# Optimization experiments

Hardware: AMD Instinct MI355X
Metric: run time of the kernel (lower is better)

## Reference

```python
import math
import jax, jax.numpy as jnp
from jax import lax

D_MODEL = 2048
BATCH = 4
SEQ = 4096
DEPTH = 1
DEC_BATCH = 8
DEC_SEQ = 64
PAST_LEN = 1024

CHUNK = 64
A_HEADS = 8
A_DK = 128
A_DV = 128
A_QK = A_HEADS * A_DK
A_WIDTH = A_HEADS * A_DV
B_HEADS = 8
B_DH = 64
B_DV = 2 * B_DH
B_QK = B_HEADS * 2 * B_DH
B_WIDTH = B_HEADS * B_DV
MIX_WIDTH = A_WIDTH + B_WIDTH
IN_SPLITS = [A_QK, 2 * A_QK, 2 * A_QK + A_WIDTH, 2 * A_QK + 2 * A_WIDTH,
             2 * A_QK + 2 * A_WIDTH + B_QK, 2 * A_QK + 2 * A_WIDTH + 2 * B_QK]
IN_COLS = 2 * A_QK + 2 * A_WIDTH + 2 * B_QK + B_WIDTH
Q_BLOCK = 128
PEER_HEADS = 8
N_KEYS = 128
N_EXPERTS = N_KEYS * N_KEYS
PEER_TOPK = 16
PEER_DQ = 256
PEER_DHALF = PEER_DQ // 2
TOKEN_BLOCK = 128
LN_EPS = 1e-5
RMS_EPS = 1e-5
DEEPNORM_ALPHA = (2.0 * DEPTH) ** 0.25
DEEPNORM_BETA = (8.0 * DEPTH) ** -0.25


def layer_norm(x, g, b):
    xf = x.astype(jnp.float32)
    mu = jnp.mean(xf, axis=-1, keepdims=True)
    var = jnp.mean(jnp.square(xf - mu), axis=-1, keepdims=True)
    return ((xf - mu) * lax.rsqrt(var + LN_EPS)).astype(x.dtype) * g + b


def rms_norm(x, g):
    xf = x.astype(jnp.float32)
    return (xf * lax.rsqrt(jnp.mean(xf * xf, axis=-1, keepdims=True) + RMS_EPS)) * g


def hgrn2_recurrence(q, k, log_f, v, s0):
    bsz, length, h, _ = q.shape
    dv = v.shape[-1]
    c = min(CHUNK, length)
    n = length // c

    def chunks(t):
        return jnp.moveaxis(t.astype(jnp.float32).reshape(bsz, n, c, h, t.shape[-1]), 1, 0)

    causal = jnp.tril(jnp.ones((c, c), dtype=bool))[None, :, :, None, None]

    def step(s, inp):
        qc, kc, lfc, vc = inp
        b = jnp.cumsum(lfc, axis=1)
        decay = jnp.exp(jnp.where(causal, b[:, :, None] - b[:, None, :], -jnp.inf))
        scores = jnp.einsum('bthk,bshk,btshk->bhts', qc, kc, decay)
        o = (jnp.einsum('bhts,bshv->bthv', scores, vc)
             + jnp.einsum('bthk,bhkv->bthv', qc * jnp.exp(b), s))
        b_end = b[:, -1]
        s_new = (jnp.exp(b_end)[..., None] * s
                 + jnp.einsum('bshk,bshv->bhkv', kc * jnp.exp(b_end[:, None] - b), vc))
        return s_new, o

    s_fin, o = lax.scan(step, s0.astype(jnp.float32),
                        (chunks(q), chunks(k), chunks(log_f), chunks(v)))
    return jnp.moveaxis(o, 0, 1).reshape(bsz, length, h, dv), s_fin


def diff_attend(q, k, v, qpos, kpos, lam):
    slopes = 2.0 ** (-8.0 * jnp.arange(1, B_HEADS + 1, dtype=jnp.float32) / B_HEADS)
    s = jnp.einsum('bthmd,bshmd->bhmts', q, k).astype(jnp.float32) * (B_DH ** -0.5)
    dist = jnp.abs(qpos[:, None] - kpos[None, :]).astype(jnp.float32)
    visible = (kpos[None, :] // CHUNK) <= (qpos[:, None] // CHUNK)
    bias = jnp.where(visible[None], -slopes[:, None, None] * dist[None], -jnp.inf)
    p = jax.nn.softmax(s + bias[None, :, None], axis=-1)
    w = p[:, :, 0] - lam * p[:, :, 1]
    return jnp.einsum('bhts,bshv->bthv', w.astype(v.dtype), v)


def diff_attention_prompt(q, k, v, lam):
    bsz, length = q.shape[0], q.shape[1]
    nq = length // Q_BLOCK
    qb = jnp.moveaxis(q.reshape(bsz, nq, Q_BLOCK, B_HEADS, 2, B_DH), 1, 0)
    kpos = jnp.arange(length)

    def block(args):
        qi, i = args
        qpos = i * Q_BLOCK + jnp.arange(Q_BLOCK)
        return diff_attend(qi, k, v, qpos, kpos, lam)

    out = lax.map(block, (qb, jnp.arange(nq)))
    return jnp.moveaxis(out, 0, 1).reshape(bsz, length, B_HEADS, B_DV)


def peer(x, wq, sub_keys, u, v):
    bsz, length, d = x.shape
    n = bsz * length
    pad = (-n) % TOKEN_BLOCK
    xb = jnp.pad(x.reshape(n, d), ((0, pad), (0, 0))).reshape(-1, TOKEN_BLOCK, d)

    def block(xt):
        q = (xt @ wq).reshape(TOKEN_BLOCK, PEER_HEADS, 2, PEER_DHALF)
        s = jnp.einsum('thcd,hckd->thck', q, sub_keys).astype(jnp.float32)
        sv, si = lax.top_k(s, PEER_TOPK)
        cand = (sv[:, :, 0, :, None] + sv[:, :, 1, None, :]).reshape(TOKEN_BLOCK, PEER_HEADS, -1)
        cid = (si[:, :, 0, :, None] * N_KEYS + si[:, :, 1, None, :]).reshape(TOKEN_BLOCK, PEER_HEADS, -1)
        cv, ci = lax.top_k(cand, PEER_TOPK)
        eidx = jnp.take_along_axis(cid, ci, axis=-1)
        g = jax.nn.softmax(cv, axis=-1)
        act = jax.nn.gelu(jnp.einsum('thkd,td->thk', u[eidx], xt).astype(jnp.float32), approximate=False)
        return jnp.einsum('thk,thkd->td', (g * act).astype(xt.dtype), v[eidx])

    y = lax.map(block, xb).reshape(-1, d)[:n]
    return y.reshape(bsz, length, d)


def trunk_layer(x, past_k, past_v, s0, lb, lam, lam_init, w_in, a_norm_g, b_norm_g, w_out,
                ln1_g, ln1_b, peer_wq, peer_sub_keys, peer_u, peer_v, ln2_g, ln2_b):
    bsz, length, _ = x.shape
    qa, fa, ia, ga, qb, kb, vb = jnp.split(jnp.einsum('bld,dc->blc', x, w_in), IN_SPLITS, axis=-1)

    f = lb + (1.0 - lb) * jax.nn.sigmoid(fa.astype(jnp.float32))
    a_heads = lambda t, dd: t.reshape(bsz, length, A_HEADS, dd)
    if s0 is None:
        s0 = jnp.zeros((bsz, A_HEADS, A_DK, A_DV), jnp.float32)
    o_a, s_new = hgrn2_recurrence(a_heads(qa, A_DK), a_heads(1.0 - f, A_DK),
                                  a_heads(jnp.log(f), A_DK), a_heads(ia, A_DV), s0)
    o_a = rms_norm(o_a, a_norm_g) * jax.nn.sigmoid(a_heads(ga, A_DV).astype(jnp.float32))

    q = qb.reshape(bsz, length, B_HEADS, 2, B_DH)
    k_new = kb.reshape(bsz, length, B_HEADS, 2 * B_DH)
    v_new = vb.reshape(bsz, length, B_HEADS, B_DV)
    if past_k is None:
        o_b = diff_attention_prompt(q, k_new.reshape(bsz, length, B_HEADS, 2, B_DH), v_new, lam)
    else:
        past = past_k.shape[1]
        k_all = jnp.concatenate([past_k.astype(k_new.dtype), k_new], axis=1)
        v_all = jnp.concatenate([past_v.astype(v_new.dtype), v_new], axis=1)
        qpos = past + jnp.arange(length)
        kpos = jnp.arange(past + length)
        o_b = diff_attend(q, k_all.reshape(bsz, past + length, B_HEADS, 2, B_DH), v_all, qpos, kpos, lam)
    o_b = rms_norm(o_b, b_norm_g) * (1.0 - lam_init)

    merged = jnp.concatenate([o_a.reshape(bsz, length, A_WIDTH),
                              o_b.reshape(bsz, length, B_WIDTH)], axis=-1).astype(x.dtype)
    x = layer_norm(DEEPNORM_ALPHA * x + merged @ w_out, ln1_g, ln1_b)
    x = layer_norm(DEEPNORM_ALPHA * x + peer(x, peer_wq, peer_sub_keys, peer_u, peer_v), ln2_g, ln2_b)
    return x, k_new, v_new, s_new


def setup_inputs(seed: int = 0) -> dict:
    key = jax.random.key(seed)
    ks = jax.random.split(key, 24)
    f32 = jnp.float32
    nrm = lambda k, shape, s: jax.random.normal(k, shape, f32) * s
    beta = DEEPNORM_BETA
    col_scale = jnp.concatenate([jnp.ones((2 * A_QK,), f32), jnp.full((A_WIDTH,), beta, f32),
                                 jnp.ones((A_WIDTH + 2 * B_QK,), f32), jnp.full((B_WIDTH,), beta, f32)])
    return {
        "x_prompt": nrm(ks[0], (BATCH, SEQ, D_MODEL), 1.0),
        "x_sample": nrm(ks[1], (DEC_BATCH, DEC_SEQ, D_MODEL), 1.0),
        "cache_k": nrm(ks[2], (DEPTH, DEC_BATCH, PAST_LEN, B_HEADS, 2 * B_DH), 1.0),
        "cache_v": nrm(ks[3], (DEPTH, DEC_BATCH, PAST_LEN, B_HEADS, B_DV), 0.5),
        "state_hgrn": nrm(ks[4], (DEPTH, DEC_BATCH, A_HEADS, A_DK, A_DV), 0.5),
        "w_in": nrm(ks[5], (DEPTH, D_MODEL, IN_COLS), D_MODEL ** -0.5) * col_scale,
        "hgrn_lb": nrm(ks[6], (DEPTH + 1, A_QK), 0.1),
        "hgrn_norm_g": 1.0 + nrm(ks[7], (DEPTH, A_DV), 0.02),
        "diff_lq1": nrm(ks[8], (DEPTH, B_DH), 0.1),
        "diff_lk1": nrm(ks[9], (DEPTH, B_DH), 0.1),
        "diff_lq2": nrm(ks[10], (DEPTH, B_DH), 0.1),
        "diff_lk2": nrm(ks[11], (DEPTH, B_DH), 0.1),
        "diff_norm_g": 1.0 + nrm(ks[12], (DEPTH, B_DV), 0.02),
        "w_out": nrm(ks[13], (DEPTH, MIX_WIDTH, D_MODEL), beta * MIX_WIDTH ** -0.5),
        "ln1_g": 1.0 + nrm(ks[14], (DEPTH, D_MODEL), 0.02),
        "ln1_b": nrm(ks[15], (DEPTH, D_MODEL), 0.02),
        "peer_wq": nrm(ks[16], (DEPTH, D_MODEL, PEER_HEADS * PEER_DQ), D_MODEL ** -0.5),
        "peer_sub_keys": nrm(ks[17], (DEPTH, PEER_HEADS, 2, N_KEYS, PEER_DHALF), PEER_DHALF ** -0.5),
        "peer_u": nrm(ks[18], (DEPTH, N_EXPERTS, D_MODEL), D_MODEL ** -0.5),
        "peer_v": nrm(ks[19], (DEPTH, N_EXPERTS, D_MODEL), beta * PEER_HEADS ** -0.5),
        "ln2_g": 1.0 + nrm(ks[20], (DEPTH, D_MODEL), 0.02),
        "ln2_b": nrm(ks[21], (DEPTH, D_MODEL), 0.02),
    }


def reference(x_prompt, x_sample, cache_k, cache_v, state_hgrn, w_in, hgrn_lb, hgrn_norm_g,
              diff_lq1, diff_lk1, diff_lq2, diff_lk2, diff_norm_g, w_out, ln1_g, ln1_b,
              peer_wq, peer_sub_keys, peer_u, peer_v, ln2_g, ln2_b):
    lower_bounds = jnp.cumsum(jax.nn.softmax(hgrn_lb.astype(jnp.float32), axis=0), axis=0)
    y_p, y_s = x_prompt, x_sample
    kp_l, vp_l, sp_l, ks_l, vs_l, ss_l = [], [], [], [], [], []
    for l in range(DEPTH):
        lam_init = 0.8 - 0.6 * math.exp(-0.3 * l)
        lam = (jnp.exp(jnp.sum(diff_lq1[l].astype(jnp.float32) * diff_lk1[l].astype(jnp.float32)))
               - jnp.exp(jnp.sum(diff_lq2[l].astype(jnp.float32) * diff_lk2[l].astype(jnp.float32)))
               + lam_init)
        shared = (lower_bounds[l], lam, lam_init, w_in[l], hgrn_norm_g[l], diff_norm_g[l], w_out[l],
                  ln1_g[l], ln1_b[l], peer_wq[l], peer_sub_keys[l], peer_u[l], peer_v[l], ln2_g[l], ln2_b[l])
        y_p, kp, vp, sp = trunk_layer(y_p, None, None, None, *shared)
        y_s, kn, vn, sn = trunk_layer(y_s, cache_k[l], cache_v[l], state_hgrn[l], *shared)
        kp_l.append(kp); vp_l.append(vp); sp_l.append(sp)
        ks_l.append(kn); vs_l.append(vn); ss_l.append(sn)
    return (y_p, y_s, jnp.stack(kp_l), jnp.stack(vp_l), jnp.stack(sp_l),
            jnp.stack(ks_l), jnp.stack(vs_l), jnp.stack(ss_l))
```

## Files before the change

kernel.hip:

```cpp
#include <hip/hip_runtime.h>
#include <hip/hip_cooperative_groups.h>
#include <stdint.h>
#include <cstdio>
namespace cg = cooperative_groups;

typedef unsigned short bf16_t;
typedef short bf16x8 __attribute__((ext_vector_type(8)));
typedef float f32x4 __attribute__((ext_vector_type(4)));
typedef unsigned u32x4 __attribute__((ext_vector_type(4)));
typedef unsigned u32x2 __attribute__((ext_vector_type(2)));

#define NTOK 16896
#define NPTOK 16384
#define LDS_BYTES 65536

#define OUT_Y   0
#define OUT_KP  34603008
#define OUT_VP  51380224
#define OUT_SP  68157440
#define OUT_KS  68681728
#define OUT_VS  69206016
#define OUT_SS  69730304

constexpr size_t SZ_XB     = (size_t)NTOK * 2048 * 2;
// ... 42 lines not shown
  float* out; char* ws;
};

typedef __bf16 bf16x2_t __attribute__((ext_vector_type(2)));
typedef float f32x2_t __attribute__((ext_vector_type(2)));
__device__ __forceinline__ unsigned pk_bf16(float lo, float hi) {
  f32x2_t f = {lo, hi};
  bf16x2_t b = __builtin_convertvector(f, bf16x2_t);
  return __builtin_bit_cast(unsigned, b);
}
__device__ __forceinline__ float bf2f(unsigned short x) { return __uint_as_float(((unsigned)x) << 16); }
__device__ __forceinline__ float bflo(unsigned x) { return __uint_as_float(x << 16); }
__device__ __forceinline__ float bfhi(unsigned x) { return __uint_as_float(x & 0xffff0000u); }
__device__ __forceinline__ f32x4 mfma16(bf16x8 a, bf16x8 b, f32x4 c) {
  return __builtin_amdgcn_mfma_f32_16x16x32_bf16(a, b, c, 0, 0, 0);
}
__device__ __forceinline__ bf16x8 mk8(unsigned a, unsigned b, unsigned c, unsigned d) {
  u32x4 v = {a, b, c, d}; return __builtin_bit_cast(bf16x8, v);
}
__device__ __forceinline__ bf16x8 mk8(u32x2 a, u32x2 b) {
  u32x4 v = {a.x, a.y, b.x, b.y}; return __builtin_bit_cast(bf16x8, v);
}
__device__ __forceinline__ float wave_sum(float v) {
#pragma unroll
  for (int o = 32; o >= 1; o >>= 1) v += __shfl_xor(v, o);
  return v;
}

__device__ void transpose_conv(const float* __restrict__ W, bf16_t* __restrict__ WT, int K, int N, char* lds) {
  float* tile = (float*)lds;
  int tid_o = threadIdx.x; asm volatile("" : "+v"(tid_o)); const int tid = tid_o;
  const int nkt = K / 64, nnt = N / 64;
  for (int t = blockIdx.x; t < nkt * nnt; t += gridDim.x) {
    const int kt = t / nnt, nt = t % nnt;
    const int c = tid & 63, r0 = tid >> 6;
#pragma unroll 4
    for (int i = 0; i < 16; ++i) {
      int r = i * 4 + r0;
      tile[r * 65 + c] = W[(size_t)(kt * 64 + r) * N + nt * 64 + c];
    }
    __syncthreads();
#pragma unroll 4
    for (int i = 0; i < 16; ++i) {
      int n = i * 4 + r0;
      float v = tile[c * 65 + n];
      WT[(size_t)(nt * 64 + n) * K + kt * 64 + c] = (bf16_t)(pk_bf16(v, 0.f) & 0xffff);
    }
    __syncthreads();
  }
}

__device__ __forceinline__ void conv8(const float* __restrict__ src, bf16_t* __restrict__ dst) {
  f32x4 a = *(const f32x4*)src, b = *(const f32x4*)(src + 4);
  u32x4 o = {pk_bf16(a.x, a.y), pk_bf16(a.z, a.w), pk_bf16(b.x, b.y), pk_bf16(b.z, b.w)};
  *(u32x4*)dst = o;
}

__device__ void phase0(const Params& p, char* lds) {
  int tid_o = threadIdx.x; asm volatile("" : "+v"(tid_o)); const int tid = tid_o, bid = blockIdx.x;
  const size_t gtid = (size_t)bid * 256 + tid, gsz = (size_t)gridDim.x * 256;
  if (bid == 0) {
    if (tid < 64) {
      float a = p.lq1[tid] * p.lk1[tid], b = p.lq2[tid] * p.lk2[tid];
      a = wave_sum(a); b = wave_sum(b);
      if (tid == 0) ((float*)(p.ws + OFF_CTR))[16] = expf(a) - expf(b) + 0.2f;
    }
    float* LB = (float*)(p.ws + OFF_LB);
    for (int k = tid; k < 1024; k += 256) {
      float a0 = p.hgrn_lb[k], a1 = p.hgrn_lb[1024 + k];
      LB[k] = 1.0f / (1.0f + expf(a1 - a0));
    }
  }
  {
    bf16_t* XB = (bf16_t*)(p.ws + OFF_XB);
    const size_t nch = (size_t)NTOK * 2048 / 8;
    for (size_t c = gtid; c < nch; c += gsz) {
      size_t e = c * 8;
      const float* src = (e < (size_t)NPTOK * 2048) ? (p.x_prompt + e) : (p.x_sample + (e - (size_t)NPTOK * 2048));
      conv8(src, XB + e);
    }
  }
  {
    bf16_t* KS = (bf16_t*)(p.ws + OFF_KS);
    for (size_t c = gtid; c < (size_t)1048576; c += gsz) {
      int d8 = c & 15, h = (c >> 4) & 7, s = (c >> 7) & 1023, b = (int)(c >> 17);
      conv8(p.cache_k + c * 8, KS + ((size_t)((b * 8 + h) * 1088 + s) * 128 + d8 * 8));
    }
  }
  {
    bf16_t* VTS = (bf16_t*)(p.ws + OFF_VTS);
    for (size_t i = gtid; i < (size_t)2097152; i += gsz) {
      int vc = i & 127, s4 = (i >> 7) & 255, h = (i >> 15) & 7, b = (int)(i >> 18);
      const float* src = p.cache_v + ((size_t)(b * 1024 + s4 * 4) * 8 + h) * 128 + vc;
      float v0 = src[0], v1 = src[1024], v2 = src[2048], v3 = src[3072];
      u32x2 o = {pk_bf16(v0, v1), pk_bf16(v2, v3)};
      *(u32x2*)(VTS + ((size_t)((b * 8 + h) * 128 + vc) * 1088 + s4 * 4)) = o;
    }
  }
  {
    bf16_t* SKB = (bf16_t*)(p.ws + OFF_SKB);
    for (size_t c = gtid; c < (size_t)32768; c += gsz) conv8(p.subk + c * 8, SKB + c * 8);
  }
  transpose_conv(p.w_in, (bf16_t*)(p.ws + OFF_WINT), 2048, 7168, lds);
  transpose_conv(p.w_out, (bf16_t*)(p.ws + OFF_WOUTT), 2048, 2048, lds);
  transpose_conv(p.wq, (bf16_t*)(p.ws + OFF_WQT), 2048, 2048, lds);
}

template <bool SWAP>
__device__ __forceinline__ void gemm_compute_tile(const char* cur, int aoff, int boff, int sw, int fq, f32x4 (&acc)[4][4]) {
#pragma unroll
  for (int ks = 0; ks < 2; ++ks) {
    bf16x8 af[4], bfr[4];
    const int ch = ((ks * 4 + fq) ^ sw) << 4;
#pragma unroll
    for (int m = 0; m < 4; ++m) af[m] = *(const bf16x8*)(cur + aoff + m * 2048 + ch);
#pragma unroll
    for (int n = 0; n < 4; ++n) bfr[n] = *(const bf16x8*)(cur + boff + n * 2048 + ch);
#pragma unroll
    for (int m = 0; m < 4; ++m)
#pragma unroll
      for (int n = 0; n < 4; ++n)
        acc[m][n] = SWAP ? mfma16(bfr[n], af[m], acc[m][n]) : mfma16(af[m], bfr[n], acc[m][n]);
  }
}

template <bool SWAP>
__device__ __forceinline__ void gemm_mainloop(const bf16_t* A, const bf16_t* B,
                                              int row0, int col0, int K, char* lds, f32x4 (&acc)[4][4]) {
  int tid_o = threadIdx.x; asm volatile("" : "+v"(tid_o)); const int tid = tid_o, lane = tid & 63, wave = tid >> 6;
  const int wm = wave >> 1, wn = wave & 1, fr = lane & 15, fq = lane >> 4;
  const int lrow = tid >> 3, lc = tid & 7;
  const int cl = lc ^ (lrow & 7);
  const bf16_t* ga = A + (size_t)(row0 + lrow) * K + cl * 8;
  const bf16_t* gb = B + (size_t)(col0 + lrow) * K + cl * 8;
  const int loff = tid * 16;
#define G_STAGE(BUF, KT) { _Pragma("unroll") for (int i = 0; i < 4; ++i) { \
      __builtin_amdgcn_global_load_lds((const unsigned*)(ga + (size_t)i * 32 * K + (KT) * 64), (unsigned*)((BUF) + loff + i * 4096), 16, 0, 0); \
      __builtin_amdgcn_global_load_lds((const unsigned*)(gb + (size_t)i * 32 * K + (KT) * 64), (unsigned*)((BUF) + 16384 + loff + i * 4096), 16, 0, 0); } }
  const int nkt = K >> 6;
  G_STAGE(lds, 0);
  __syncthreads();
  const int aoff = (wm * 64 + fr) * 128, boff = 16384 + (wn * 64 + fr) * 128;
  const int sw = fr & 7;
  for (int kt = 0; kt < nkt; ++kt) {
    char* cur = lds + (kt & 1) * 32768;
    char* nxt = lds + ((kt + 1) & 1) * 32768;
    if (kt + 1 < nkt) G_STAGE(nxt, kt + 1);
    gemm_compute_tile<SWAP>(cur, aoff, boff, sw, fq, acc);
    __syncthreads();
  }
#undef G_STAGE
}

template <bool SWAP>
__device__ __forceinline__ void gemm_mainloop_big(const bf16_t* A, const bf16_t* B,
                                                  int row0, int col0, int K, char* lds, f32x4 (&acc)[8][4]) {
  int tid_o = threadIdx.x; asm volatile("" : "+v"(tid_o)); const int tid = tid_o, lane = tid & 63, wave = tid >> 6;
  const int wm = wave >> 1, wn = wave & 1, fr = lane & 15, fq = lane >> 4;
  const int lrow = tid >> 3, lc = tid & 7;
  const int cl = lc ^ (lrow & 7);
  const bf16_t* ga = A + (size_t)(row0 + lrow) * K + cl * 8;
  const bf16_t* gb = B + (size_t)(col0 + lrow) * K + cl * 8;
  const int loff = tid * 16;
  const int nkt = K >> 6;
  const int aoff = (wm * 128 + fr) * 128, boff = 32768 + (wn * 64 + fr) * 128;
  const int sw = fr & 7;
  for (int kt = 0; kt < nkt; ++kt) {
#pragma unroll
    for (int i = 0; i < 8; ++i)
      __builtin_amdgcn_global_load_lds((const unsigned*)(ga + (size_t)i * 32 * K + kt * 64), (unsigned*)(lds + loff + i * 4096), 16, 0, 0);
#pragma unroll
    for (int i = 0; i < 4; ++i)
      __builtin_amdgcn_global_load_lds((const unsigned*)(gb + (size_t)i * 32 * K + kt * 64), (unsigned*)(lds + 32768 + loff + i * 4096), 16, 0, 0);
    __syncthreads();
#pragma unroll
    for (int ks = 0; ks < 2; ++ks) {
      bf16x8 af[8], bfr[4];
      const int ch = ((ks * 4 + fq) ^ sw) << 4;
#pragma unroll
      for (int m = 0; m < 8; ++m) af[m] = *(const bf16x8*)(lds + aoff + m * 2048 + ch);
#pragma unroll
      for (int n = 0; n < 4; ++n) bfr[n] = *(const bf16x8*)(lds + boff + n * 2048 + ch);
#pragma unroll
      for (int m = 0; m < 8; ++m)
#pragma unroll
        for (int n = 0; n < 4; ++n)
          acc[m][n] = SWAP ? mfma16(bfr[n], af[m], acc[m][n]) : mfma16(af[m], bfr[n], acc[m][n]);
    }
    __syncthreads();
  }
}

template <bool SWAP>
__device__ void gemm1_tile(const Params& p, int mt, int nt, char* lds) {
  f32x4 acc[8][4];
#pragma unroll
  for (int m = 0; m < 8; ++m)
#pragma unroll
    for (int n = 0; n < 4; ++n) acc[m][n] = (f32x4){0.f, 0.f, 0.f, 0.f};
  gemm_mainloop_big<SWAP>((const bf16_t*)(p.ws + OFF_XB), (const bf16_t*)(p.ws + OFF_WINT), mt * 256, nt * 128, 2048, lds, acc);
  int tidv = threadIdx.x; asm volatile("" : "+v"(tidv));
  const int tid = tidv, lane = tid & 63, wave = tid >> 6;
  const int wm = wave >> 1, wn = wave & 1, fr = lane & 15, fq = lane >> 4;
  const int seg = nt >> 3, h = nt & 7;
  const bool samp = (mt * 256 >= NPTOK);
  if (SWAP) {
    const float* LB = (const float*)(p.ws + OFF_LB);
#pragma unroll
    for (int m = 0; m < 8; ++m) {
      const int tok = mt * 256 + wm * 128 + m * 16 + fr;
#pragma unroll
      for (int n = 0; n < 4; ++n) {
        const int cl = wn * 64 + n * 16 + fq * 4;
        const int kidx = h * 128 + cl;
        f32x4 v = acc[m][n];
        if (seg == 0) {
          u32x2 o = {pk_bf16(v.x, v.y), pk_bf16(v.z, v.w)};
          *(u32x2*)((bf16_t*)(p.ws + OFF_QA) + (size_t)tok * 1024 + kidx) = o;
        } else if (seg == 1) {
          f32x4 lb = *(const f32x4*)(LB + kidx);
          f32x4 o;
          o.x = lb.x + (1.f - lb.x) / (1.f + __expf(-v.x));
          o.y = lb.y + (1.f - lb.y) / (1.f + __expf(-v.y));
          o.z = lb.z + (1.f - lb.z) / (1.f + __expf(-v.z));
          o.w = lb.w + (1.f - lb.w) / (1.f + __expf(-v.w));
          *(f32x4*)((float*)(p.ws + OFF_LOGF) + (size_t)tok * 1024 + kidx) = o;
        } else if (seg == 3) {
          float s0 = 1.f / (1.f + __expf(-v.x)), s1 = 1.f / (1.f + __expf(-v.y));
          float s2 = 1.f / (1.f + __expf(-v.z)), s3 = 1.f / (1.f + __expf(-v.w));
          u32x2 o = {pk_bf16(s0, s1), pk_bf16(s2, s3)};
          *(u32x2*)((bf16_t*)(p.ws + OFF_GA) + (size_t)tok * 1024 + kidx) = o;
        } else if (seg == 4) {
          const float sc = 0.18033688011112042f;
          u32x2 o = {pk_bf16(v.x * sc, v.y * sc), pk_bf16(v.z * sc, v.w * sc)};
          *(u32x2*)((bf16_t*)(p.ws + OFF_QB) + (size_t)tok * 1024 + kidx) = o;
        } else {
          u32x2 o = {pk_bf16(v.x, v.y), pk_bf16(v.z, v.w)};
          if (!samp) {
            *(f32x4*)(p.out + OUT_KP + (size_t)tok * 1024 + kidx) = v;
            const int b = tok >> 12, t = tok & 4095;
            *(u32x2*)((bf16_t*)(p.ws + OFF_KP) + ((size_t)((b * 8 + h) * 4096 + t) * 128 + cl)) = o;
          } else {
            const int ts = tok - NPTOK;
            *(f32x4*)(p.out + OUT_KS + (size_t)ts * 1024 + kidx) = v;
            const int b = ts >> 6, t = ts & 63;
            *(u32x2*)((bf16_t*)(p.ws + OFF_KS) + ((size_t)((b * 8 + h) * 1088 + 1024 + t) * 128 + cl)) = o;
          }
        }
      }
    }
  } else {
#pragma unroll
    for (int m = 0; m < 8; ++m) {
      const int tok0 = mt * 256 + wm * 128 + m * 16 + fq * 4;
#pragma unroll
      for (int n = 0; n < 4; ++n) {
        const int cl = wn * 64 + n * 16 + fr;
        f32x4 v = acc[m][n];
        u32x2 o = {pk_bf16(v.x, v.y), pk_bf16(v.z, v.w)};
        if (seg == 2) {
          bf16_t* IAT = (bf16_t*)(p.ws + OFF_IAT);
          if (!samp) {
            const int b = tok0 >> 12, t = tok0 & 4095;
            *(u32x2*)(IAT + ((size_t)((b * 8 + h) * 128 + cl) * 4096 + t)) = o;
          } else {
            const int ts = tok0 - NPTOK, b = ts >> 6, t = ts & 63;
            *(u32x2*)(IAT + (size_t)32 * 128 * 4096 + ((size_t)((b * 8 + h) * 128 + cl) * 64 + t)) = o;
          }
        } else {
          if (!samp) {
            float* ov = p.out + OUT_VP + (size_t)tok0 * 1024 + h * 128 + cl;
            ov[0] = v.x; ov[1024] = v.y; ov[2048] = v.z; ov[3072] = v.w;
            const int b = tok0 >> 12, t = tok0 & 4095;
            *(u32x2*)((bf16_t*)(p.ws + OFF_VTP) + ((size_t)((b * 8 + h) * 128 + cl) * 4096 + t)) = o;
          } else {
            const int ts = tok0 - NPTOK, b = ts >> 6, t = ts & 63;
            float* ov = p.out + OUT_VS + (size_t)ts * 1024 + h * 128 + cl;
            ov[0] = v.x; ov[1024] = v.y; ov[2048] = v.z; ov[3072] = v.w;
            *(u32x2*)((bf16_t*)(p.ws + OFF_VTS) + ((size_t)((b * 8 + h) * 128 + cl) * 1088 + 1024 + t)) = o;
          }
        }
      }
    }
  }
}

__device__ void phase1(const Params& p, char* lds) {
  const int xcd = blockIdx.x & 7, lb = blockIdx.x >> 3, nbx = gridDim.x >> 3;
  const int nM = NTOK / 256, nNx = 7;
  for (int li = lb; li < nM * nNx; li += nbx) {
    const int mt = li / nNx, nt = (li % nNx) * 8 + xcd;
    const int seg = nt >> 3;
    if (seg == 2 || seg == 6) gemm1_tile<false>(p, mt, nt, lds);
    else gemm1_tile<true>(p, mt, nt, lds);
  }
}

template <int MODE>
__device__ void gemm23(const Params& p, char* lds) {
  const int xcd = blockIdx.x & 7, lb = blockIdx.x >> 3, nbx = gridDim.x >> 3;
  const int nM = NTOK / 128, nNx = 2;
  const bf16_t* A = (const bf16_t*)(p.ws + (MODE == 0 ? OFF_MERGED : OFF_X1B));
  const bf16_t* B = (const bf16_t*)(p.ws + (MODE == 0 ? OFF_WOUTT : OFF_WQT));
  int tid_o = threadIdx.x; asm volatile("" : "+v"(tid_o)); const int tid = tid_o, lane = tid & 63, wave = tid >> 6;
  const int wm = wave >> 1, wn = wave & 1, fr = lane & 15, fq = lane >> 4;
  for (int li = lb; li < nM * nNx; li += nbx) {
    const int mt = li / nNx, nt = (li % nNx) * 8 + xcd;
    f32x4 acc[4][4];
#pragma unroll
    for (int m = 0; m < 4; ++m)
#pragma unroll
      for (int n = 0; n < 4; ++n) acc[m][n] = (f32x4){0.f, 0.f, 0.f, 0.f};
    gemm_mainloop<true>(A, B, mt * 128, nt * 128, 2048, lds, acc);
#pragma unroll
    for (int m = 0; m < 4; ++m) {
      const int tok = mt * 128 + wm * 64 + m * 16 + fr;
#pragma unroll
      for (int n = 0; n < 4; ++n) {
        const int col = nt * 128 + wn * 64 + n * 16 + fq * 4;
        f32x4 v = acc[m][n];
        if (MODE == 0) {
          const float* xin = (tok < NPTOK) ? (p.x_prompt + (size_t)tok * 2048) : (p.x_sample + (size_t)(tok - NPTOK) * 2048);
          f32x4 xv = *(const f32x4*)(xin + col);
          const float al = 1.189207115002721f;
          u32x2 o = {pk_bf16(al * xv.x + v.x, al * xv.y + v.y), pk_bf16(al * xv.z + v.z, al * xv.w + v.w)};
          *(u32x2*)((bf16_t*)(p.ws + OFF_X1B) + (size_t)tok * 2048 + col) = o;
        } else {
          u32x2 o = {pk_bf16(v.x, v.y), pk_bf16(v.z, v.w)};
          *(u32x2*)((bf16_t*)(p.ws + OFF_QP) + (size_t)tok * 2048 + col) = o;
        }
      }
    }
  }
}

__device__ void hgrn_item(const Params& p, int kind, int b, int h, char* lds, int mode, int c0) {
  int tid_o = threadIdx.x; asm volatile("" : "+v"(tid_o)); const int tid = tid_o, lane = tid & 63, w = tid >> 6, fr = lane & 15, fq = lane >> 4;
  const int tokbase = kind == 0 ? b * 4096 : NPTOK + b * 64;
  const int c_begin = mode == 0 ? 0 : c0, nch = mode == 0 ? (kind == 0 ? 64 : 1) : c0 + 1;
  u32x2* LSb = (u32x2*)(p.ws + OFF_LS) + ((size_t)((b * 8 + h) * 64 + c0) * 16) * 256 + tid;
  const bf16_t* IATb = (const bf16_t*)(p.ws + OFF_IAT) +
      (kind == 0 ? (size_t)((b * 8 + h) * 128) * 4096 : (size_t)32 * 128 * 4096 + (size_t)((b * 8 + h) * 128) * 64);
  const int iat_stride = kind == 0 ? 4096 : 64;
  const float* LOGF = (const float*)(p.ws + OFF_LOGF);
  const bf16_t* QA = (const bf16_t*)(p.ws + OFF_QA);
  const bf16_t* GA = (const bf16_t*)(p.ws + OFF_GA);
  bf16_t* MERGED = (bf16_t*)(p.ws + OFF_MERGED);

  f32x4 S[8][2];
  if (mode == 2) {
#pragma unroll
    for (int kt = 0; kt < 8; ++kt)
#pragma unroll
      for (int vv = 0; vv < 2; ++vv) {
        u32x2 t = LSb[(kt * 2 + vv) * 256];
        S[kt][vv] = (f32x4){bflo(t.x), bfhi(t.x), bflo(t.y), bfhi(t.y)};
      }
  } else if (kind == 0) {
#pragma unroll
    for (int kt = 0; kt < 8; ++kt)
#pragma unroll
      for (int vv = 0; vv < 2; ++vv) S[kt][vv] = (f32x4){0.f, 0.f, 0.f, 0.f};
  } else {
    const float* st = p.state + (size_t)((b * 8 + h) * 128) * 128 + (4 * fq) * 128 + 32 * w + fr;
#pragma unroll
    for (int kt = 0; kt < 8; ++kt)
#pragma unroll
      for (int vv = 0; vv < 2; ++vv)
#pragma unroll
        for (int j = 0; j < 4; ++j) S[kt][vv][j] = st[(16 * kt + j) * 128 + 16 * vv];
  }
  f32x4 gn[2];
#pragma unroll
  for (int vv = 0; vv < 2; ++vv) gn[vv] = *(const f32x4*)(p.hgrn_g + 32 * w + 16 * vv + 4 * fq);

  const int ekp = tid & 63, eq = tid >> 6;

  u32x4 gR[8];
  unsigned qn[16];
#pragma unroll
  for (int i = 0; i < 8; ++i) {
    int id = tid + 256 * i, row = id >> 5, cc = id & 31;
    gR[i] = *(const u32x4*)(LOGF + (size_t)(tokbase + c_begin * 64 + row) * 1024 + h * 128 + cc * 4);
  }
#pragma unroll
  for (int i = 0; i < 16; ++i) qn[i] = *(const unsigned*)(QA + (size_t)(tokbase + c_begin * 64 + 16 * eq + i) * 1024 + h * 128 + 2 * ekp);
  for (int c = c_begin; c < nch; ++c) {
    int zz = 0; asm volatile("" : "+v"(zz));
    int tidv = threadIdx.x; asm volatile("" : "+v"(tidv));
    const int tid = tidv, lane = tid & 63, w = tid >> 6, fr = lane & 15, fq = lane >> 4, ekp = tid & 63, eq = tid >> 6;
    char* L = lds + zz;
    float* Dl = (float*)(L + 57344);
    float* part = (float*)(L + 57856);
    const int tok0 = tokbase + c * 64 + zz;
#pragma unroll
    for (int i = 0; i < 8; ++i) {
      int id = tid + 256 * i, row = id >> 5, cc = id & 31;
      *(u32x4*)(L + row * 512 + cc * 16) = gR[i];
    }
    unsigned qv[16];
#pragma unroll
    for (int i = 0; i < 16; ++i) qv[i] = qn[i];
    if (c + 1 < nch) {
#pragma unroll
      for (int i = 0; i < 8; ++i) {
        int id = tid + 256 * i, row = id >> 5, cc = id & 31;
        gR[i] = *(const u32x4*)(LOGF + (size_t)(tok0 + 64 + row) * 1024 + h * 128 + cc * 4);
      }
    }
    bf16x8 vfr[2][2];
#pragma unroll
    for (int ss = 0; ss < 2; ++ss)
#pragma unroll
      for (int vv = 0; vv < 2; ++vv)
        vfr[ss][vv] = *(const bf16x8*)(IATb + (size_t)(32 * w + 16 * vv + fr) * iat_stride + c * 64 + zz + 32 * ss + 8 * fq);
    __syncthreads();
    typedef float f32x2 __attribute__((ext_vector_type(2)));
    f32x2 gv[16];
    const float* Gl = (const float*)L;
    float* qtot = (float*)(L + 58880);
    float tot0 = 1.f, tot1 = 1.f;
#pragma unroll
    for (int i = 0; i < 16; ++i) { gv[i] = *(const f32x2*)(Gl + (16 * eq + i) * 128 + 2 * ekp); tot0 *= gv[i].x; tot1 *= gv[i].y; }
    qtot[eq * 128 + 2 * ekp] = tot0; qtot[eq * 128 + 2 * ekp + 1] = tot1;
    __syncthreads();
    {
      float run0 = 1.f, run1 = 1.f;
      for (int qq = 0; qq < eq; ++qq) { run0 *= qtot[qq * 128 + 2 * ekp]; run1 *= qtot[qq * 128 + 2 * ekp + 1]; }
      const int k0 = 2 * ekp;
#pragma unroll
      for (int i4 = 0; i4 < 4; ++i4) {
        float ka[4], kb[4];
#pragma unroll
        for (int ii = 0; ii < 4; ++ii) {
          const int i = i4 * 4 + ii, t = 16 * eq + i;
          const float f0 = gv[i].x, f1 = gv[i].y;
          run0 *= f0; run1 *= f1;
          const float q0 = bflo(qv[i]) * run0, q1 = bfhi(qv[i]) * run1;
          const float kk0 = (1.f - f0) * __builtin_amdgcn_rcpf(run0), kk1 = (1.f - f1) * __builtin_amdgcn_rcpf(run1);
          ka[ii] = kk0; kb[ii] = kk1;
          const int o = (t * 128 + ((((k0 >> 3) ^ (t & 15)) << 3) | (k0 & 7))) * 2;
          if (mode != 1) {
            *(unsigned*)(L + o) = pk_bf16(q0, q1);
            *(unsigned*)(L + 16384 + o) = pk_bf16(kk0, kk1);
          }
        }
        const int t0 = 16 * eq + i4 * 4;
        u32x2 oa = {pk_bf16(ka[0], ka[1]), pk_bf16(ka[2], ka[3])};
        u32x2 ob = {pk_bf16(kb[0], kb[1]), pk_bf16(kb[2], kb[3])};
        if (mode != 2) {
          *(u32x2*)(L + 32768 + k0 * 128 + ((((t0 >> 3) ^ (k0 & 7)) << 4) | ((t0 & 7) << 1))) = oa;
          *(u32x2*)(L + 32768 + (k0 + 1) * 128 + ((((t0 >> 3) ^ ((k0 + 1) & 7)) << 4) | ((t0 & 7) << 1))) = ob;
        }
      }
      if (eq == 3) { Dl[k0] = run0; Dl[k0 + 1] = run1; }
    }
    if (c + 1 < nch) {
#pragma unroll
      for (int i = 0; i < 16; ++i) qn[i] = *(const unsigned*)(QA + (size_t)(tok0 + 64 + 16 * eq + i) * 1024 + h * 128 + 2 * ekp);
    }
    __syncthreads();
    if (mode != 1) {
      bf16x8 qf[4];
#pragma unroll
      for (int ks = 0; ks < 4; ++ks) {
        const int t = 16 * w + fr;
        qf[ks] = *(const bf16x8*)(L + t * 256 + (((4 * ks + fq) ^ (t & 15)) << 4));
      }
#pragma unroll
      for (int st = 0; st < 4; ++st) {
        f32x4 a = {0.f, 0.f, 0.f, 0.f};
#pragma unroll
        for (int ks = 0; ks < 4; ++ks) {
          const int s = 16 * st + fr;
          bf16x8 kf = *(const bf16x8*)(L + 16384 + s * 256 + (((4 * ks + fq) ^ (s & 15)) << 4));
          a = mfma16(kf, qf[ks], a);
        }
        const int t = 16 * w + fr, s0 = 16 * st + 4 * fq;
        float p0 = (s0 + 0 <= t) ? a.x : 0.f, p1 = (s0 + 1 <= t) ? a.y : 0.f;
        float p2 = (s0 + 2 <= t) ? a.z : 0.f, p3 = (s0 + 3 <= t) ? a.w : 0.f;
        u32x2 o2 = {pk_bf16(p0, p1), pk_bf16(p2, p3)};
        *(u32x2*)(L + 49152 + t * 128 + ((((s0 >> 3) ^ (t & 7)) << 4) | ((s0 & 7) << 1))) = o2;
      }
    }
    f32x4 O[2][4];
#pragma unroll
// ... 201 lines not shown
        const int key = kkey + 16 * i;
        *(u32x4*)(Ln + key * 256 + ((kc ^ (key & 15)) << 4)) = rk[i];
        const int r = vrow + 32 * i;
        *(u32x4*)(Ln + 16384 + r * 128 + ((vc ^ ((r >> 1) & 7)) << 4)) = rv[i];
      }
    }
    if (it + 2 < nkt) {
#pragma unroll
      for (int i = 0; i < 4; ++i) {
        rk[i] = *(const u32x4*)(Kb + (size_t)((kt - 2) * 64 + zz + kkey + 16 * i) * 128 + kc * 8);
        rv[i] = *(const u32x4*)(Vb + (size_t)(vrow + 32 * i) * vstride + (kt - 2) * 64 + zz + vc * 8);
      }
    }
    const float kposf = (float)(kt * 64 + 4 * fq) - qposf;
    bf16x8 pf[2][2];
    bool live[2];
#pragma unroll
    for (int m = 0; m < 2; ++m) {
      f32x4 s[4];
#pragma unroll
      for (int k16 = 0; k16 < 4; ++k16) {
        s[k16] = (f32x4){0.f, 0.f, 0.f, 0.f};
        const int key = 16 * k16 + fr;
#pragma unroll
        for (int ks2 = 0; ks2 < 2; ++ks2) {
          bf16x8 kf = *(const bf16x8*)(L + key * 256 + (((8 * m + 4 * ks2 + fq) ^ (key & 15)) << 4));
          s[k16] = mfma16(kf, qf[2 * m + ks2], s[k16]);
        }
      }
      float tmax = -1e30f;
#pragma unroll
      for (int k16 = 0; k16 < 4; ++k16)
#pragma unroll
        for (int j = 0; j < 4; ++j) {
          const float d = kposf + (float)(16 * k16 + j);
          const float v = s[k16][j] - slope2 * fabsf(d);
          s[k16][j] = v;
          tmax = fmaxf(tmax, v);
        }
      tmax = fmaxf(tmax, __shfl_xor(tmax, 16));
      tmax = fmaxf(tmax, __shfl_xor(tmax, 32));
      live[m] = !__all(tmax - mx[m] < -40.f);
      if (live[m]) {
        const float mnew = fmaxf(mx[m], tmax);
        const float alpha = __builtin_amdgcn_exp2f(mx[m] - mnew);
        mx[m] = mnew;
        float psum = 0.f;
#pragma unroll
        for (int k16 = 0; k16 < 4; ++k16)
#pragma unroll
          for (int j = 0; j < 4; ++j) { const float e = __builtin_amdgcn_exp2f(s[k16][j] - mnew); s[k16][j] = e; psum += e; }
        ls[m] = ls[m] * alpha + psum;
        if (m == 0) {
#pragma unroll
          for (int i = 0; i < 8; ++i) { O0[i].x *= alpha; O0[i].y *= alpha; O0[i].z *= alpha; O0[i].w *= alpha; }
        } else {
#pragma unroll
          for (int i = 0; i < 8; ++i) { O1[i].x *= alpha; O1[i].y *= alpha; O1[i].z *= alpha; O1[i].w *= alpha; }
        }
#pragma unroll
        for (int ks = 0; ks < 2; ++ks)
          pf[m][ks] = mk8(pk_bf16(s[2 * ks].x, s[2 * ks].y), pk_bf16(s[2 * ks].z, s[2 * ks].w),
                          pk_bf16(s[2 * ks + 1].x, s[2 * ks + 1].y), pk_bf16(s[2 * ks + 1].z, s[2 * ks + 1].w));
      } else {
#pragma unroll
        for (int ks = 0; ks < 2; ++ks) pf[m][ks] = mk8(0u, 0u, 0u, 0u);
      }
    }
    if (live[0] || live[1]) {
#pragma unroll
      for (int vt = 0; vt < 8; ++vt) {
        const int r = 16 * vt + fr;
        const int rs = (r >> 1) & 7;
#pragma unroll
        for (int ks = 0; ks < 2; ++ks) {
          const int u0 = 8 * ks + fq, u1 = 8 * ks + 4 + fq;
          u32x2 a0 = *(const u32x2*)(L + 16384 + r * 128 + (((u0 >> 1) ^ rs) << 4) + ((u0 & 1) << 3));
          u32x2 a1 = *(const u32x2*)(L + 16384 + r * 128 + (((u1 >> 1) ^ rs) << 4) + ((u1 & 1) << 3));
          bf16x8 vf = mk8(a0, a1);
          O0[vt] = mfma16(vf, pf[0][ks], O0[vt]);
          O1[vt] = mfma16(vf, pf[1][ks], O1[vt]);
        }
      }
    }
    __syncthreads();
  }
  float l0 = ls[0], l1 = ls[1];
  l0 += __shfl_xor(l0, 16); l0 += __shfl_xor(l0, 32);
  l1 += __shfl_xor(l1, 16); l1 += __shfl_xor(l1, 32);
  const float lam = ((const float*)(p.ws + OFF_CTR))[16];
  const float i0 = 1.f / l0, i1 = lam / l1;
  float ssq = 0.f;
#pragma unroll
  for (int vt = 0; vt < 8; ++vt) {
#pragma unroll
    for (int j = 0; j < 4; ++j) {
      const float o = O0[vt][j] * i0 - O1[vt][j] * i1;
      O0[vt][j] = o;
      ssq += o * o;
    }
  }
  ssq += __shfl_xor(ssq, 16);
  ssq += __shfl_xor(ssq, 32);
  const float r = rsqrtf(ssq * (1.f / 128.f) + 1e-5f) * 0.8f;
  bf16_t* mo = (bf16_t*)(p.ws + OFF_MERGED) + (size_t)tok * 2048 + 1024 + h * 128;
#pragma unroll
  for (int vt = 0; vt < 8; ++vt) {
    f32x4 g = *(const f32x4*)(p.diff_g + 16 * vt + 4 * fq);
    u32x2 ov = {pk_bf16(O0[vt].x * r * g.x, O0[vt].y * r * g.y), pk_bf16(O0[vt].z * r * g.z, O0[vt].w * r * g.w)};
    *(u32x2*)(mo + 16 * vt + 4 * fq) = ov;
  }
}


__device__ void quant_item(const Params& p, int item) {
  int tid_o = threadIdx.x; asm volatile("" : "+v"(tid_o)); const int tid = tid_o, lane = tid & 63, w = tid >> 6;
  unsigned char* U8 = (unsigned char*)(p.ws + OFF_UB);
  float* SCL = (float*)(p.ws + OFF_SCL);
  for (int rr = 0; rr < 16; ++rr) {
    const int row = item * 64 + rr * 4 + w;
    const float* srow = row < 16384 ? p.pu + (size_t)row * 2048 : p.pv + (size_t)(row - 16384) * 2048;
    f32x4 v[8];
    float am = 0.f;
#pragma unroll
    for (int i = 0; i < 8; ++i) {
      v[i] = *(const f32x4*)(srow + 256 * i + lane * 4);
      am = fmaxf(fmaxf(am, fmaxf(fabsf(v[i].x), fabsf(v[i].y))), fmaxf(fabsf(v[i].z), fabsf(v[i].w)));
    }
#pragma unroll
    for (int o = 32; o >= 1; o >>= 1) am = fmaxf(am, __shfl_xor(am, o));
    const float sc = am > 0.f ? 224.f / am : 1.f;
    unsigned char* drow = U8 + (size_t)row * 2048;
#pragma unroll
    for (int i = 0; i < 8; ++i) {
      int pk = __builtin_amdgcn_cvt_pk_fp8_f32(v[i].x * sc, v[i].y * sc, 0, false);
      pk = __builtin_amdgcn_cvt_pk_fp8_f32(v[i].z * sc, v[i].w * sc, pk, true);
      *(int*)(drow + 256 * i + lane * 4) = pk;
    }
    if (lane == 0) SCL[row] = am > 0.f ? am * (1.f / 224.f) : 1.f;
  }
}

__device__ void phase2(const Params& p, char* lds, int rep, int par) {
  unsigned* ctr = (unsigned*)(p.ws + OFF_CTR) + rep;
  int* sitem = (int*)lds;
  const int nA = par ? 2048 : 0;
  for (;;) {
    __syncthreads();
    if (threadIdx.x == 0) *sitem = (int)atomicAdd(ctr, 1u);
    __syncthreads();
    int item = *sitem;
    __syncthreads();
    if (item >= nA + 2208) break;
    if (item < 2 * nA) {
      if (!(item & 1)) { const int ia = item >> 1; hgrn_item(p, 0, (ia & 31) >> 3, ia & 7, lds, 1, ia >> 5); continue; }
      item >>= 1;
    } else item -= nA;
    if (item < 96) {
      const int kind = item < 32 ? 0 : 1, ii = item < 32 ? item : item - 32;
      if (kind == 0 && par) continue;
      hgrn_item(p, kind, ii >> 3, ii & 7, lds, 0, 0);
    } else {
      const int kind = item < 160 ? 1 : 0, j = item - 160;
      attn_item(p, kind, kind ? item - 96 : (j & 31), kind ? 0 : 63 - (j >> 5), lds);
    }
  }
}

__device__ void phase2b(const Params& p) {
  for (int item = blockIdx.x; item < 256; item += gridDim.x) hgrn_scan_item(p, item >> 3, item & 7);
}

__device__ void phase2c(const Params& p, char* lds) {
  for (int item = blockIdx.x; item < 2048; item += gridDim.x) {
    __syncthreads();
    hgrn_item(p, 0, (item & 31) >> 3, item & 7, lds, 2, item >> 5);
  }
}

__device__ void phase4(const Params& p) {
  int tid_o = threadIdx.x; asm volatile("" : "+v"(tid_o)); const int tid = tid_o, lane = tid & 63, w = tid >> 6;
  bf16_t* X1B = (bf16_t*)(p.ws + OFF_X1B);
  for (int row = blockIdx.x * 4 + w; row < NTOK; row += gridDim.x * 4) {
    bf16_t* xr = X1B + (size_t)row * 2048;
    float v[4][8];
    float s = 0.f;
#pragma unroll
    for (int i = 0; i < 4; ++i) {
      u32x4 t = *(const u32x4*)(xr + 512 * i + lane * 8);
      v[i][0] = bflo(t.x); v[i][1] = bfhi(t.x); v[i][2] = bflo(t.y); v[i][3] = bfhi(t.y);
      v[i][4] = bflo(t.z); v[i][5] = bfhi(t.z); v[i][6] = bflo(t.w); v[i][7] = bfhi(t.w);
#pragma unroll
      for (int e = 0; e < 8; ++e) s += v[i][e];
    }
    s = wave_sum(s);
    const float mean = s * (1.f / 2048.f);
    float q = 0.f;
#pragma unroll
    for (int i = 0; i < 4; ++i)
#pragma unroll
      for (int e = 0; e < 8; ++e) { const float d = v[i][e] - mean; q += d * d; }
    q = wave_sum(q);
    const float rs = rsqrtf(q * (1.f / 2048.f) + 1e-5f);
#pragma unroll
    for (int i = 0; i < 4; ++i) {
      const int col = 512 * i + lane * 8;
      f32x4 g0 = *(const f32x4*)(p.ln1_g + col), g1 = *(const f32x4*)(p.ln1_g + col + 4);
      f32x4 b0 = *(const f32x4*)(p.ln1_b + col), b1 = *(const f32x4*)(p.ln1_b + col + 4);
      u32x4 o;
      o.x = pk_bf16((v[i][0] - mean) * rs * g0.x + b0.x, (v[i][1] - mean) * rs * g0.y + b0.y);
      o.y = pk_bf16((v[i][2] - mean) * rs * g0.z + b0.z, (v[i][3] - mean) * rs * g0.w + b0.w);
      o.z = pk_bf16((v[i][4] - mean) * rs * g1.x + b1.x, (v[i][5] - mean) * rs * g1.y + b1.y);
      o.w = pk_bf16((v[i][6] - mean) * rs * g1.z + b1.z, (v[i][7] - mean) * rs * g1.w + b1.w);
      *(u32x4*)(xr + col) = o;
    }
  }
}

__device__ __forceinline__ unsigned f2key(float f) {
  unsigned b = __float_as_uint(f);
  return (b & 0x80000000u) ? ~b : (b | 0x80000000u);
}
__device__ __forceinline__ float key2f(unsigned k) {
  unsigned b = (k & 0x80000000u) ? (k & 0x7fffffffu) : ~k;
  return __uint_as_float(b);
}

__device__ __forceinline__ unsigned row_allmax(unsigned x) {
  x = max(x, (unsigned)__builtin_amdgcn_update_dpp(0, (int)x, 0x121, 0xF, 0xF, false));
  x = max(x, (unsigned)__builtin_amdgcn_update_dpp(0, (int)x, 0x122, 0xF, 0xF, false));
  x = max(x, (unsigned)__builtin_amdgcn_update_dpp(0, (int)x, 0x124, 0xF, 0xF, false));
  x = max(x, (unsigned)__builtin_amdgcn_update_dpp(0, (int)x, 0x128, 0xF, 0xF, false));
  return x;
}
__device__ __forceinline__ float row_allsum(float x) {
  x += __int_as_float(__builtin_amdgcn_update_dpp(0, __float_as_int(x), 0x121, 0xF, 0xF, false));
  x += __int_as_float(__builtin_amdgcn_update_dpp(0, __float_as_int(x), 0x122, 0xF, 0xF, false));
  x += __int_as_float(__builtin_amdgcn_update_dpp(0, __float_as_int(x), 0x124, 0xF, 0xF, false));
  x += __int_as_float(__builtin_amdgcn_update_dpp(0, __float_as_int(x), 0x128, 0xF, 0xF, false));
  return x;
}
#define CE_DESC(a, b) { const unsigned _hi = max(a, b), _lo = min(a, b); a = _hi; b = _lo; }

__device__ void phase6(const Params& p, char* lds) {
  int tid_o = threadIdx.x; asm volatile("" : "+v"(tid_o)); const int tid = tid_o, lane = tid & 63, w = tid >> 6, fr = lane & 15, fq = lane >> 4;
  const bf16_t* QP = (const bf16_t*)(p.ws + OFF_QP);
  const bf16_t* SKB = (const bf16_t*)(p.ws + OFF_SKB);
  int* EIDX = (int*)(p.ws + OFF_EIDX);
  float* GATE = (float*)(p.ws + OFF_GATE);
  const bool qfirst = ((blockIdx.x >> 3) & 1) != 0;
  if (qfirst) for (int qi = blockIdx.x; qi < 512; qi += gridDim.x) quant_item(p, qi);
  unsigned char* tbl = (unsigned char*)lds;
  __syncthreads();
  if (tid < 64) tbl[tid] = 0xFF;
  __syncthreads();
  {
    const int i = tid >> 4, j = tid & 15;
    if ((i + 1) * (j + 1) <= 16) {
      int rank = j;
      for (int ii = 0; ii < i; ++ii) rank += 16 / (ii + 1);
      tbl[rank] = (unsigned char)((i << 4) | j);
    }
  }
  __syncthreads();
  int pi[4], pj[4]; bool pvalid[4];
#pragma unroll
  for (int s = 0; s < 4; ++s) {
    const int pidx = fr + 16 * s;
    const unsigned code = tbl[pidx];
    pvalid[s] = (pidx < 50);
    pi[s] = pvalid[s] ? (int)(code >> 4) : 0;
    pj[s] = pvalid[s] ? (int)(code & 15) : 0;
  }
  const int rowbase = lane & 48;
  __syncthreads();
  {
    const int hh = blockIdx.x & 7;
#pragma unroll 1
    for (int c = 0; c < 2; ++c)
#pragma unroll 4
      for (int i = 0; i < 8; ++i) {
        const int id = tid + 256 * i, key = id >> 4, ch = id & 15;
        u32x4 v = *(const u32x4*)(SKB + (size_t)((hh * 2 + c) * 128 + key) * 128 + ch * 8);
        *(u32x4*)(lds + c * 32768 + key * 256 + ((ch ^ (key & 15)) << 4)) = v;
      }
  }
  __syncthreads();
  for (int item = blockIdx.x; item < 264 * 8; item += gridDim.x) {
    int zz = 0; asm volatile("" : "+v"(zz));
    const char* L = lds + zz;
    const int tile = item >> 3, h = item & 7;
    const int tok0 = tile * 64;
    unsigned Lst[2][4];
#pragma unroll
    for (int c = 0; c < 2; ++c) {
      unsigned K[8][4];
      {
        bf16x8 af[4];
        const bf16_t* qp = QP + (size_t)(tok0 + 16 * w + fr) * 2048 + h * 256 + c * 128;
#pragma unroll
        for (int ks = 0; ks < 4; ++ks) af[ks] = *(const bf16x8*)(qp + 32 * ks + 8 * fq);
#pragma unroll
        for (int kt = 0; kt < 8; ++kt) {
          f32x4 a = {0.f, 0.f, 0.f, 0.f};
#pragma unroll
          for (int ks = 0; ks < 4; ++ks) {
            const int key = 16 * kt + fr;
            bf16x8 bfr = *(const bf16x8*)(L + c * 32768 + key * 256 + (((4 * ks + fq) ^ (key & 15)) << 4));
            a = mfma16(af[ks], bfr, a);
          }
// ... 290 lines not shown
```

Baseline: 3.424 ms.

## Use 256-row tiles for out/query GEMMs and reorder phase2 work queue

The W_out and PEER query GEMMs now use 256x128 tiles via a templated big mainloop for the prompt rows, with 128-row tiles kept for the sample tail. The aim is to raise arithmetic intensity and halve B-tile reloads, at the cost of more accumulator registers, no double buffering in that mainloop, and fewer tiles for load balance. Separately, the phase2 dynamic queue no longer interleaves HGRN chunk items with attention items. All HGRN items now come first, then the rest.

```diff
diff --git a/kernel.hip b/kernel.hip
--- a/kernel.hip
+++ b/kernel.hip
@@ -218,9 +218,9 @@
 #undef G_STAGE
 }
 
-template <bool SWAP>
+template <int MT, bool SWAP>
 __device__ __forceinline__ void gemm_mainloop_big(const bf16_t* A, const bf16_t* B,
-                                                  int row0, int col0, int K, char* lds, f32x4 (&acc)[8][4]) {
+                                                  int row0, int col0, int K, char* lds, f32x4 (&acc)[MT][4]) {
   int tid_o = threadIdx.x; asm volatile("" : "+v"(tid_o)); const int tid = tid_o, lane = tid & 63, wave = tid >> 6;
   const int wm = wave >> 1, wn = wave & 1, fr = lane & 15, fq = lane >> 4;
   const int lrow = tid >> 3, lc = tid & 7;
@@ -229,26 +229,27 @@
   const bf16_t* gb = B + (size_t)(col0 + lrow) * K + cl * 8;
   const int loff = tid * 16;
   const int nkt = K >> 6;
-  const int aoff = (wm * 128 + fr) * 128, boff = 32768 + (wn * 64 + fr) * 128;
+  constexpr int BOFF = MT * 32 * 128;
+  const int aoff = (wm * (MT * 16) + fr) * 128, boff = BOFF + (wn * 64 + fr) * 128;
   const int sw = fr & 7;
   for (int kt = 0; kt < nkt; ++kt) {
 #pragma unroll
-    for (int i = 0; i < 8; ++i)
+    for (int i = 0; i < MT; ++i)
       __builtin_amdgcn_global_load_lds((const unsigned*)(ga + (size_t)i * 32 * K + kt * 64), (unsigned*)(lds + loff + i * 4096), 16, 0, 0);
 #pragma unroll
     for (int i = 0; i < 4; ++i)
-      __builtin_amdgcn_global_load_lds((const unsigned*)(gb + (size_t)i * 32 * K + kt * 64), (unsigned*)(lds + 32768 + loff + i * 4096), 16, 0, 0);
+      __builtin_amdgcn_global_load_lds((const unsigned*)(gb + (size_t)i * 32 * K + kt * 64), (unsigned*)(lds + BOFF + loff + i * 4096), 16, 0, 0);
     __syncthreads();
 #pragma unroll
     for (int ks = 0; ks < 2; ++ks) {
-      bf16x8 af[8], bfr[4];
+      bf16x8 af[MT], bfr[4];
       const int ch = ((ks * 4 + fq) ^ sw) << 4;
 #pragma unroll
-      for (int m = 0; m < 8; ++m) af[m] = *(const bf16x8*)(lds + aoff + m * 2048 + ch);
+      for (int m = 0; m < MT; ++m) af[m] = *(const bf16x8*)(lds + aoff + m * 2048 + ch);
 #pragma unroll
       for (int n = 0; n < 4; ++n) bfr[n] = *(const bf16x8*)(lds + boff + n * 2048 + ch);
 #pragma unroll
-      for (int m = 0; m < 8; ++m)
+      for (int m = 0; m < MT; ++m)
 #pragma unroll
         for (int n = 0; n < 4; ++n)
           acc[m][n] = SWAP ? mfma16(bfr[n], af[m], acc[m][n]) : mfma16(af[m], bfr[n], acc[m][n]);
@@ -264,7 +265,7 @@
   for (int m = 0; m < 8; ++m)
 #pragma unroll
     for (int n = 0; n < 4; ++n) acc[m][n] = (f32x4){0.f, 0.f, 0.f, 0.f};
-  gemm_mainloop_big<SWAP>((const bf16_t*)(p.ws + OFF_XB), (const bf16_t*)(p.ws + OFF_WINT), mt * 256, nt * 128, 2048, lds, acc);
+  gemm_mainloop_big<8, SWAP>((const bf16_t*)(p.ws + OFF_XB), (const bf16_t*)(p.ws + OFF_WINT), mt * 256, nt * 128, 2048, lds, acc);
   int tidv = threadIdx.x; asm volatile("" : "+v"(tidv));
   const int tid = tidv, lane = tid & 63, wave = tid >> 6;
   const int wm = wave >> 1, wn = wave & 1, fr = lane & 15, fq = lane >> 4;
@@ -362,42 +363,45 @@
   }
 }
 
+template <int MODE, int MT>
+__device__ void gemm23_tile(const Params& p, int row0, int nt, char* lds) {
+  const bf16_t* A = (const bf16_t*)(p.ws + (MODE == 0 ? OFF_MERGED : OFF_X1B));
+  const bf16_t* B = (const bf16_t*)(p.ws + (MODE == 0 ? OFF_WOUTT : OFF_WQT));
+  f32x4 acc[MT][4];
+#pragma unroll
+  for (int m = 0; m < MT; ++m)
+#pragma unroll
+    for (int n = 0; n < 4; ++n) acc[m][n] = (f32x4){0.f, 0.f, 0.f, 0.f};
+  if (MT == 4) gemm_mainloop<true>(A, B, row0, nt * 128, 2048, lds, (f32x4(&)[4][4])acc);
+  else gemm_mainloop_big<MT, true>(A, B, row0, nt * 128, 2048, lds, acc);
+  int tid_o = threadIdx.x; asm volatile("" : "+v"(tid_o)); const int tid = tid_o, lane = tid & 63, wave = tid >> 6;
+  const int wm = wave >> 1, wn = wave & 1, fr = lane & 15, fq = lane >> 4;
+#pragma unroll
+  for (int m = 0; m < MT; ++m) {
+    const int tok = row0 + wm * (MT * 16) + m * 16 + fr;
+#pragma unroll
+    for (int n = 0; n < 4; ++n) {
+      const int col = nt * 128 + wn * 64 + n * 16 + fq * 4;
+      f32x4 v = acc[m][n];
+      if (MODE == 0) {
+        const float* xin = (tok < NPTOK) ? (p.x_prompt + (size_t)tok * 2048) : (p.x_sample + (size_t)(tok - NPTOK) * 2048);
+        f32x4 xv = *(const f32x4*)(xin + col);
+        const float al = 1.189207115002721f;
+        u32x2 o = {pk_bf16(al * xv.x + v.x, al * xv.y + v.y), pk_bf16(al * xv.z + v.z, al * xv.w + v.w)};
+        *(u32x2*)((bf16_t*)(p.ws + OFF_X1B) + (size_t)tok * 2048 + col) = o;
+      } else {
+        u32x2 o = {pk_bf16(v.x, v.y), pk_bf16(v.z, v.w)};
+        *(u32x2*)((bf16_t*)(p.ws + OFF_QP) + (size_t)tok * 2048 + col) = o;
+      }
+    }
+  }
+}
+
 template <int MODE>
 __device__ void gemm23(const Params& p, char* lds) {
   const int xcd = blockIdx.x & 7, lb = blockIdx.x >> 3, nbx = gridDim.x >> 3;
-  const int nM = NTOK / 128, nNx = 2;
-  const bf16_t* A = (const bf16_t*)(p.ws + (MODE == 0 ? OFF_MERGED : OFF_X1B));
-  const bf16_t* B = (const bf16_t*)(p.ws + (MODE == 0 ? OFF_WOUTT : OFF_WQT));
-  int tid_o = threadIdx.x; asm volatile("" : "+v"(tid_o)); const int tid = tid_o, lane = tid & 63, wave = tid >> 6;
-  const int wm = wave >> 1, wn = wave & 1, fr = lane & 15, fq = lane >> 4;
-  for (int li = lb; li < nM * nNx; li += nbx) {
-    const int mt = li / nNx, nt = (li % nNx) * 8 + xcd;
-    f32x4 acc[4][4];
-#pragma unroll
-    for (int m = 0; m < 4; ++m)
-#pragma unroll
-      for (int n = 0; n < 4; ++n) acc[m][n] = (f32x4){0.f, 0.f, 0.f, 0.f};
-    gemm_mainloop<true>(A, B, mt * 128, nt * 128, 2048, lds, acc);
-#pragma unroll
-    for (int m = 0; m < 4; ++m) {
-      const int tok = mt * 128 + wm * 64 + m * 16 + fr;
-#pragma unroll
-      for (int n = 0; n < 4; ++n) {
-        const int col = nt * 128 + wn * 64 + n * 16 + fq * 4;
-        f32x4 v = acc[m][n];
-        if (MODE == 0) {
-          const float* xin = (tok < NPTOK) ? (p.x_prompt + (size_t)tok * 2048) : (p.x_sample + (size_t)(tok - NPTOK) * 2048);
-          f32x4 xv = *(const f32x4*)(xin + col);
-          const float al = 1.189207115002721f;
-          u32x2 o = {pk_bf16(al * xv.x + v.x, al * xv.y + v.y), pk_bf16(al * xv.z + v.z, al * xv.w + v.w)};
-          *(u32x2*)((bf16_t*)(p.ws + OFF_X1B) + (size_t)tok * 2048 + col) = o;
-        } else {
-          u32x2 o = {pk_bf16(v.x, v.y), pk_bf16(v.z, v.w)};
-          *(u32x2*)((bf16_t*)(p.ws + OFF_QP) + (size_t)tok * 2048 + col) = o;
-        }
-      }
-    }
-  }
+  for (int li = lb; li < 64 * 2; li += nbx) gemm23_tile<MODE, 8>(p, (li >> 1) * 256, (li & 1) * 8 + xcd, lds);
+  for (int li = lb; li < 4 * 2; li += nbx) gemm23_tile<MODE, 4>(p, NPTOK + (li >> 1) * 128, (li & 1) * 8 + xcd, lds);
 }
 
 __device__ void hgrn_item(const Params& p, int kind, int b, int h, char* lds, int mode, int c0) {
@@ -905,10 +909,8 @@
     int item = *sitem;
     __syncthreads();
     if (item >= nA + 2208) break;
-    if (item < 2 * nA) {
-      if (!(item & 1)) { const int ia = item >> 1; hgrn_item(p, 0, (ia & 31) >> 3, ia & 7, lds, 1, ia >> 5); continue; }
-      item >>= 1;
-    } else item -= nA;
+    if (item < nA) { hgrn_item(p, 0, (item & 31) >> 3, item & 7, lds, 1, item >> 5); continue; }
+    item -= nA;
     if (item < 96) {
       const int kind = item < 32 ? 0 : 1, ii = item < 32 ? item : item - 32;
       if (kind == 0 && par) continue;
```

Result: no change. 3.373 ms (-1.5%).
